# Kernel optimization log

Hardware: AMD Instinct MI355X
Metric: run time of the kernel (lower is better)

The kernel has to match this reference:

```python
import math
import jax
import jax.numpy as jnp
from jax import lax
import numpy as np


D_MODEL = 1024
BATCH = 4
SEQ = 4096
DEPTH = 2
DEC_BATCH = 2
DEC_SEQ = 16384

GRID_W = 64
PLE_DIM = 256
D_FF = 2816
QBLK = 128
NORM_EPS = 1e-6
ROPE_THETA = 10000.0
NEG_INF = -1e30

HA = 8
Q_RANK = 256
KV_RANK = 128
NOPE_A = 64
ROPE_A = 32
V_A = 64
QK_A = NOPE_A + ROPE_A

HD = 64
DIL_PAIRS = ((128, 1), (512, 4), (2048, 16))
N_GROUPS_B = 3
HPG_B = 4
N_HEADS_B = N_GROUPS_B * HPG_B
T5_BUCKETS = 32
T5_MAX_DIST = 1024

HC = 8
KVC = 2
GC = HC // KVC

N_BRANCH = 3
A_COLS = Q_RANK + KV_RANK + ROPE_A
B_COLS = 3 * N_HEADS_B * HD
C_COLS = (HC + 2 * KVC) * HD
IN_COLS = A_COLS + B_COLS + C_COLS


def rmsnorm(x, g):
    xf = x.astype(jnp.float32)
    y = xf * lax.rsqrt(jnp.mean(xf * xf, axis=-1, keepdims=True) + NORM_EPS)
    return (y * g.astype(jnp.float32)).astype(x.dtype)


def swiglu(x, w_in, w_out):
    a, b = jnp.split(x @ w_in, 2, axis=-1)
    return (jax.nn.silu(a) * b) @ w_out


def rope(x, pos):
    half = x.shape[-1] // 2
    freqs = (ROPE_THETA ** (-np.arange(half) / half)).astype(np.float32)
    ang = pos.astype(jnp.float32)[:, None] * jnp.asarray(freqs)[None, :]
    cos = jnp.cos(ang)[:, None, :].astype(x.dtype)
    sin = jnp.sin(ang)[:, None, :].astype(x.dtype)
    x1, x2 = x[..., :half], x[..., half:]
    return jnp.concatenate([x1 * cos - x2 * sin, x1 * sin + x2 * cos], axis=-1)


def dense_attn(q, k, v, scale):
    B, S, Hk, G, dk = q.shape
    nq = S // QBLK
    qb = q.reshape(B, nq, QBLK, Hk, G, dk).transpose(1, 0, 2, 3, 4, 5)

    def one_block(qi):
        s = jnp.einsum('bqhgd,bkhd->bhgqk', qi, k).astype(jnp.float32) * scale
        p = jax.nn.softmax(s, axis=-1).astype(v.dtype)
        return jnp.einsum('bhgqk,bkhd->bqhgd', p, v)

    o = lax.map(one_block, qb)
    return o.transpose(1, 0, 2, 3, 4, 5).reshape(B, S, Hk, G, v.shape[-1])


def t5_bucket(rel):
    nb = T5_BUCKETS // 2
    max_exact = nb // 2
    n = np.abs(rel)
    large = max_exact + (np.log(np.maximum(n, 1) / max_exact) / math.log(T5_MAX_DIST / max_exact) * (nb - max_exact)).astype(np.int32)
    large = np.minimum(large, nb - 1)
    return (rel > 0).astype(np.int32) * nb + np.where(n < max_exact, n, large).astype(np.int32)


def local_attn(q, k, v, bias, R):
    N, L, H, dh = q.shape
    nb = -(-L // R)
    Lp = nb * R
    qp = jnp.pad(q, ((0, 0), (0, Lp - L), (0, 0), (0, 0))).reshape(N, nb, R, H, dh)
    kpad = ((0, 0), (R, Lp - L + R), (0, 0), (0, 0))
    kb = jnp.pad(k, kpad).reshape(N, nb + 2, R, H, dh)
    vb = jnp.pad(v, kpad).reshape(N, nb + 2, R, H, dh)
    kw = jnp.concatenate([kb[:, :-2], kb[:, 1:-1], kb[:, 2:]], axis=2)
    vw = jnp.concatenate([vb[:, :-2], vb[:, 1:-1], vb[:, 2:]], axis=2)
    qpos = np.arange(Lp).reshape(nb, R)[:, :, None]
    kpos = (np.arange(nb)[:, None] * R - R + np.arange(3 * R)[None, :])[:, None, :]
    valid = (np.abs(kpos - qpos) <= R) & (kpos >= 0) & (kpos < L)
    s = jnp.einsum('nbqhd,nbkhd->nbhqk', qp, kw).astype(jnp.float32) * (dh ** -0.5) + bias
    s = jnp.where(jnp.asarray(valid)[None, :, None], s, NEG_INF)
    lse = jax.nn.logsumexp(s, axis=-1)
    p = jnp.exp(s - lse[..., None]).astype(v.dtype)
    o = jnp.einsum('nbhqk,nbkhd->nbqhd', p, vw).reshape(N, Lp, H, dh)[:, :L]
    lse = lse.transpose(0, 1, 3, 2).reshape(N, Lp, H)[:, :L]
    return o, lse


def dilated_group(q, k, v, tab, window, dil):
    B, S, H, dh = q.shape
    R = window // (2 * dil)
    L = S // dil

    def split(t):
        return t.reshape(B, L, dil, H, dh).transpose(0, 2, 1, 3, 4).reshape(B * dil, L, H, dh)

    qi = np.arange(R)[:, None]
    kj = np.arange(3 * R)[None, :]
    bucket = t5_bucket((kj - R - qi) * dil)
    bias = jnp.transpose(tab[bucket], (2, 0, 1)).astype(jnp.float32)
    o, lse = local_attn(split(q), split(k), split(v), bias, R)
    o = o.reshape(B, dil, L, H, dh).transpose(0, 2, 1, 3, 4).reshape(B, S, H, dh)
    lse = lse.reshape(B, dil, L, H).transpose(0, 2, 1, 3).reshape(B, S, H)
    return o, lse


def mla_mixer(a_in, pos, g_cq, g_ckv, w_uq, w_ukv, g_q, g_k):
    B, S, _ = a_in.shape
    c_q = rmsnorm(a_in[..., :Q_RANK], g_cq)
    c_kv = rmsnorm(a_in[..., Q_RANK:Q_RANK + KV_RANK], g_ckv)
    k_rope = a_in[..., Q_RANK + KV_RANK:][:, :, None, :]
    q = (c_q @ w_uq).reshape(B, S, HA, QK_A)
    kv = (c_kv @ w_ukv).reshape(B, S, HA, NOPE_A + V_A)
    q_nope = rmsnorm(q[..., :NOPE_A], g_q[:NOPE_A])
    q_rope = rope(rmsnorm(q[..., NOPE_A:], g_q[NOPE_A:]), pos)
    k_nope = rmsnorm(kv[..., :NOPE_A], g_k[:NOPE_A])
    k_rope = rope(rmsnorm(k_rope, g_k[NOPE_A:]), pos)
    q = jnp.concatenate([q_nope, q_rope], axis=-1)
    k = jnp.concatenate([k_nope, jnp.broadcast_to(k_rope, (B, S, HA, ROPE_A))], axis=-1)
    v = kv[..., NOPE_A:]
    o = dense_attn(q[:, :, :, None, :], k, v, QK_A ** -0.5)
    return o.reshape(B, S, HA * V_A)


def dilated_mixer(b_in, g_q, g_k, rel_bias):
    B, S, _ = b_in.shape
    qkv = b_in.reshape(B, S, 3, N_GROUPS_B, HPG_B, HD)
    q = rmsnorm(qkv[:, :, 0], g_q)
    k = rmsnorm(qkv[:, :, 1], g_k)
    v = qkv[:, :, 2]
    outs = []
    lses = []
    for g, (window, dil) in enumerate(DIL_PAIRS):
        tab = rel_bias[:, g * HPG_B:(g + 1) * HPG_B]
        o, l = dilated_group(q[:, :, g], k[:, :, g], v[:, :, g], tab, window, dil)
        outs.append(o)
        lses.append(l)
    outs = jnp.stack(outs, axis=0)
    lses = jnp.stack(lses, axis=0)
    alpha = jax.nn.softmax(lses, axis=0).astype(outs.dtype)
    o = jnp.sum(alpha[..., None] * outs, axis=0)
    return o.reshape(B, S, HPG_B * HD)


def axial_rope(t, row_pos, col_pos):
    h = t.shape[-1] // 2
    return jnp.concatenate([rope(t[..., :h], row_pos), rope(t[..., h:], col_pos)], axis=-1)


def axial_gqa_mixer(c_in, row_pos, col_pos, g_q, g_k):
    B, S, _ = c_in.shape
    q = c_in[..., :HC * HD].reshape(B, S, HC, HD)
    k = c_in[..., HC * HD:(HC + KVC) * HD].reshape(B, S, KVC, HD)
    v = c_in[..., (HC + KVC) * HD:].reshape(B, S, KVC, HD)
    q = axial_rope(rmsnorm(q, g_q), row_pos, col_pos)
    k = axial_rope(rmsnorm(k, g_k), row_pos, col_pos)
    o = dense_attn(q.reshape(B, S, KVC, GC, HD), k, v, HD ** -0.5)
    return o.reshape(B, S, HC * HD)


def _layer(x, pe, W, i, pos, row_pos, col_pos):
    B, S, _ = x.shape
    x = x + 0.5 * swiglu(rmsnorm(x, W['g_ffn1'][i]), W['w_ffn1_in'][i], W['w_ffn1_out'][i])
    u = rmsnorm(x, W['g_mix'][i])
    proj = u @ W['w_in'][i]
    a_in = proj[..., :A_COLS]
    b_in = proj[..., A_COLS:A_COLS + B_COLS]
    c_in = proj[..., A_COLS + B_COLS:]
    o_a = mla_mixer(a_in, pos, W['g_cq'][i], W['g_ckv'][i], W['w_uq'][i], W['w_ukv'][i], W['g_qa'][i], W['g_ka'][i])
    o_b = dilated_mixer(b_in, W['g_qb'][i], W['g_kb'][i], W['rel_bias'])
    o_c = axial_gqa_mixer(c_in, row_pos, col_pos, W['g_qc'][i], W['g_kc'][i])
    gates = jax.nn.sigmoid(u @ W['w_gate'][i] + W['b_gate'][i]).reshape(B, S, N_BRANCH, D_MODEL)
    merged = (gates[:, :, 0] * (o_a @ W['w_oa'][i])
              + gates[:, :, 1] * (o_b @ W['w_ob'][i])
              + gates[:, :, 2] * (o_c @ W['w_oc'][i]))
    x = x + merged @ W['w_out'][i]
    x = x + 0.5 * swiglu(rmsnorm(x, W['g_ffn2'][i]), W['w_ffn2_in'][i], W['w_ffn2_out'][i])
    g = jax.nn.sigmoid(rmsnorm(x, W['g_ple'][i]) @ W['w_pg'][i])
    return x + g * (pe @ W['w_ple'][i])


def _trunk(x, p, W):
    S = x.shape[1]
    rows = S // GRID_W
    pos = jnp.arange(S, dtype=jnp.int32)
    row_pos = jnp.repeat(jnp.arange(rows, dtype=jnp.int32), GRID_W)
    col_pos = pos % GRID_W
    for i in range(DEPTH):
        x = _layer(x, p[i], W, i, pos, row_pos, col_pos)
    return x


def setup_inputs(seed: int = 0) -> dict:
    key = jax.random.key(seed)
    keys = jax.random.split(key, 32)
    cnt = [0]

    def nk():
        k = keys[cnt[0]]
        cnt[0] += 1
        return k

    def nrm(shape, fan_in):
        return jax.random.normal(nk(), shape, jnp.float32) * (fan_in ** -0.5)

    def gain(shape):
        return 1.0 + 0.05 * jax.random.normal(nk(), shape, jnp.float32)

    L = DEPTH
    return {
        'x_prompt': jax.random.normal(nk(), (BATCH, SEQ, D_MODEL), jnp.float32),
        'x_sample': jax.random.normal(nk(), (DEC_BATCH, DEC_SEQ, D_MODEL), jnp.float32),
        'p_prompt': jax.random.normal(nk(), (DEPTH, BATCH, SEQ, PLE_DIM), jnp.float32),
        'p_sample': jax.random.normal(nk(), (DEPTH, DEC_BATCH, DEC_SEQ, PLE_DIM), jnp.float32),
        'g_ffn1': gain((L, D_MODEL)),
        'w_ffn1_in': nrm((L, D_MODEL, 2 * D_FF), D_MODEL),
        'w_ffn1_out': nrm((L, D_FF, D_MODEL), D_FF),
        'g_mix': gain((L, D_MODEL)),
        'w_in': nrm((L, D_MODEL, IN_COLS), D_MODEL),
        'g_cq': gain((L, Q_RANK)),
        'g_ckv': gain((L, KV_RANK)),
        'w_uq': nrm((L, Q_RANK, HA * QK_A), Q_RANK),
        'w_ukv': nrm((L, KV_RANK, HA * (NOPE_A + V_A)), KV_RANK),
        'g_qa': gain((L, QK_A)),
        'g_ka': gain((L, QK_A)),
        'g_qb': gain((L, HD)),
        'g_kb': gain((L, HD)),
        'rel_bias': 0.5 * jax.random.normal(nk(), (T5_BUCKETS, N_HEADS_B), jnp.float32),
        'g_qc': gain((L, HD)),
        'g_kc': gain((L, HD)),
        'w_gate': nrm((L, D_MODEL, N_BRANCH * D_MODEL), D_MODEL),
        'b_gate': 0.1 * jax.random.normal(nk(), (L, N_BRANCH * D_MODEL), jnp.float32),
        'w_oa': nrm((L, HA * V_A, D_MODEL), HA * V_A),
        'w_ob': nrm((L, HPG_B * HD, D_MODEL), HPG_B * HD),
        'w_oc': nrm((L, HC * HD, D_MODEL), HC * HD),
        'w_out': nrm((L, D_MODEL, D_MODEL), D_MODEL),
        'g_ffn2': gain((L, D_MODEL)),
        'w_ffn2_in': nrm((L, D_MODEL, 2 * D_FF), D_MODEL),
        'w_ffn2_out': nrm((L, D_FF, D_MODEL), D_FF),
        'g_ple': gain((L, D_MODEL)),
        'w_pg': nrm((L, D_MODEL, D_MODEL), D_MODEL),
        'w_ple': nrm((L, PLE_DIM, D_MODEL), PLE_DIM),
    }


def reference(x_prompt, x_sample, p_prompt, p_sample, g_ffn1, w_ffn1_in, w_ffn1_out, g_mix, w_in,
              g_cq, g_ckv, w_uq, w_ukv, g_qa, g_ka, g_qb, g_kb, rel_bias, g_qc, g_kc,
              w_gate, b_gate, w_oa, w_ob, w_oc, w_out, g_ffn2, w_ffn2_in, w_ffn2_out,
              g_ple, w_pg, w_ple):
    W = dict(g_ffn1=g_ffn1, w_ffn1_in=w_ffn1_in, w_ffn1_out=w_ffn1_out, g_mix=g_mix, w_in=w_in,
             g_cq=g_cq, g_ckv=g_ckv, w_uq=w_uq, w_ukv=w_ukv, g_qa=g_qa, g_ka=g_ka,
             g_qb=g_qb, g_kb=g_kb, rel_bias=rel_bias, g_qc=g_qc, g_kc=g_kc,
# ... rest of the reference not shown
```

## Files before the change

### kernel.hip

```cpp
#include <hip/hip_runtime.h>
#include <hip/hip_cooperative_groups.h>
#include <stdint.h>
#include <cstdio>
namespace cg = cooperative_groups;

typedef unsigned short bf16_t;
typedef short bf16x8 __attribute__((ext_vector_type(8)));
typedef float f32x16 __attribute__((ext_vector_type(16)));
typedef float f32x4 __attribute__((ext_vector_type(4)));
typedef float f32x2 __attribute__((ext_vector_type(2)));
typedef unsigned u32x4 __attribute__((ext_vector_type(4)));
typedef unsigned u32x2 __attribute__((ext_vector_type(2)));
typedef __bf16 bf16x2_t __attribute__((ext_vector_type(2)));
#define DI __device__ __forceinline__
#define MFMA(a, b, c) __builtin_amdgcn_mfma_f32_32x32x16_bf16((a), (b), (c), 0, 0, 0)

constexpr int TC = 16384;
constexpr int DM = 1024;
constexpr int DFF = 2816;
constexpr float EPS = 1e-6f;
constexpr float LOG2E = 1.4426950408889634f;
constexpr float LN2 = 0.6931471805599453f;
constexpr int NTHREADS = 256;

constexpr size_t W_FFN1_IN = 0;
constexpr size_t W_FFN1_OUT = W_FFN1_IN + (size_t)5632 * 1024;
constexpr size_t W_IN = W_FFN1_OUT + (size_t)1024 * 2816;
constexpr size_t W_GATE = W_IN + (size_t)3584 * 1024;
constexpr size_t W_UQ = W_GATE + (size_t)3072 * 1024;
constexpr size_t W_UKV = W_UQ + (size_t)768 * 256;
constexpr size_t W_OA = W_UKV + (size_t)1024 * 128;
constexpr size_t W_OB = W_OA + (size_t)1024 * 512;
constexpr size_t W_OC = W_OB + (size_t)1024 * 256;
constexpr size_t W_OUT = W_OC + (size_t)1024 * 512;
constexpr size_t W_FFN2_IN = W_OUT + (size_t)1024 * 1024;
constexpr size_t W_FFN2_OUT = W_FFN2_IN + (size_t)5632 * 1024;
constexpr size_t W_PG = W_FFN2_OUT + (size_t)1024 * 2816;
constexpr size_t W_PLE = W_PG + (size_t)1024 * 1024;
constexpr size_t W_LAYER = W_PLE + (size_t)1024 * 256;

constexpr size_t AL(size_t x) { return (x + 255) & ~(size_t)255; }
constexpr size_t OFF_W = 0;
constexpr size_t OFF_BAR = AL(OFF_W + 2 * W_LAYER * 2);
constexpr size_t OFF_ROPE = AL(OFF_BAR + 16384);
constexpr size_t OFF_BIAS = AL(OFF_ROPE + (size_t)16384 * 16 * 8);
constexpr size_t OFF_SS = AL(OFF_BIAS + 12 * 132 * 4);
constexpr size_t OFF_XB = AL(OFF_SS + (size_t)3 * 6 * TC * 4);
constexpr size_t OFF_PEB = AL(OFF_XB + (size_t)TC * 1024 * 2);
constexpr size_t OFF_BIG = AL(OFF_PEB + (size_t)2 * TC * 256 * 2);
constexpr size_t OFF_ACT = OFF_BIG;
constexpr size_t OFF_CQ = OFF_BIG;
constexpr size_t OFF_CKV = AL(OFF_CQ + (size_t)TC * 256 * 2);
constexpr size_t OFF_QA = AL(OFF_CKV + (size_t)TC * 128 * 2);
constexpr size_t OFF_KA = AL(OFF_QA + (size_t)TC * 768 * 2);
constexpr size_t OFF_VTA = AL(OFF_KA + (size_t)TC * 768 * 2);
constexpr size_t OFF_QB = AL(OFF_VTA + (size_t)TC * 512 * 2);
constexpr size_t OFF_KB = AL(OFF_QB + (size_t)TC * 768 * 2);
constexpr size_t OFF_VTB = AL(OFF_KB + (size_t)TC * 768 * 2);
constexpr size_t OFF_QC = AL(OFF_VTB + (size_t)TC * 768 * 2);
constexpr size_t OFF_KC = AL(OFF_QC + (size_t)TC * 512 * 2);
constexpr size_t OFF_VTC = AL(OFF_KC + (size_t)TC * 128 * 2);
constexpr size_t OFF_OA = AL(OFF_VTC + (size_t)TC * 128 * 2);
constexpr size_t OFF_OBG = AL(OFF_OA + (size_t)TC * 512 * 2);
constexpr size_t OFF_LSE = AL(OFF_OBG + (size_t)TC * 768 * 2);
constexpr size_t OFF_OB = AL(OFF_LSE + (size_t)TC * 12 * 4);
constexpr size_t OFF_OC = AL(OFF_OB + (size_t)TC * 256 * 2);
constexpr size_t OFF_MRG = AL(OFF_OC + (size_t)TC * 512 * 2);
constexpr size_t OFF_END = AL(OFF_MRG + (size_t)TC * 1024 * 2);
static_assert(OFF_END < (size_t)500 * 1024 * 1024, "workspace too large");
static_assert(OFF_ACT + (size_t)TC * DFF * 2 <= OFF_END, "act fits");

// ... 48 lines not shown
      const int nn = r * 4 + rq;
      dst[(size_t)(n0 + nn) * K + k0 + c] = f2bf(lds[nn * 65 + c]);
    }
    __syncthreads();
  }
}

template <int NJ> DI void zero_acc(f32x16 (&acc)[2][NJ]) {
#pragma unroll
  for (int i = 0; i < 2; ++i)
#pragma unroll
    for (int j = 0; j < NJ; ++j)
#pragma unroll
      for (int r = 0; r < 16; ++r) acc[i][j][r] = 0.f;
}

template <int NJ> DI void gemm_mainloop(const bf16_t* __restrict__ A, int lda, const bf16_t* __restrict__ Bt, int ldb, int K, f32x16 (&acc)[2][NJ], char* lds) {
  const int tid = tid_(), lane = tid & 63, w = tid >> 6, wm = w >> 1, wn = w & 1;
  const int lr = tid >> 3, lc = tid & 7;
  const bf16_t* ap = A + (size_t)lr * lda + lc * 8;
  const bf16_t* bp = Bt + (size_t)lr * ldb + lc * 8;
  const size_t astep = (size_t)32 * lda, bstep = (size_t)32 * ldb;
  constexpr int NB = 2 * NJ;
  u32x4 ra[4], rb[NB];
#pragma unroll
  for (int i = 0; i < 4; ++i) ra[i] = *(const u32x4*)(ap + i * astep);
#pragma unroll
  for (int i = 0; i < NB; ++i) rb[i] = *(const u32x4*)(bp + i * bstep);
  const int wofs = lr * LROW + lc * 16;
#pragma unroll
  for (int i = 0; i < 4; ++i) *(u32x4*)(lds + wofs + i * 32 * LROW) = ra[i];
#pragma unroll
  for (int i = 0; i < NB; ++i) *(u32x4*)(lds + STAGE_OP + wofs + i * 32 * LROW) = rb[i];
  __syncthreads();
  const int nk = K >> 6;
  const int a_rd = (wm * 64 + (lane & 31)) * LROW + (lane >> 5) * 16;
  const int b_rd = STAGE_OP + (wn * 32 * NJ + (lane & 31)) * LROW + (lane >> 5) * 16;
  for (int kt = 0; kt < nk; ++kt) {
    const char* st = lds + (kt & 1) * STAGE;
    const bool more = (kt + 1 < nk);
    if (more) {
      ap += 64; bp += 64;
#pragma unroll
      for (int i = 0; i < 4; ++i) ra[i] = *(const u32x4*)(ap + i * astep);
#pragma unroll
      for (int i = 0; i < NB; ++i) rb[i] = *(const u32x4*)(bp + i * bstep);
    }
#pragma unroll
    for (int ks = 0; ks < 4; ++ks) {
      const bf16x8 a0 = *(const bf16x8*)(st + a_rd + ks * 32);
      const bf16x8 a1 = *(const bf16x8*)(st + a_rd + 32 * LROW + ks * 32);
#pragma unroll
      for (int j = 0; j < NJ; ++j) {
        const bf16x8 b = *(const bf16x8*)(st + b_rd + j * 32 * LROW + ks * 32);
        acc[0][j] = MFMA(a0, b, acc[0][j]);
        acc[1][j] = MFMA(a1, b, acc[1][j]);
      }
    }
    if (more) {
      char* sn = lds + ((kt + 1) & 1) * STAGE;
#pragma unroll
      for (int i = 0; i < 4; ++i) *(u32x4*)(sn + wofs + i * 32 * LROW) = ra[i];
#pragma unroll
      for (int i = 0; i < NB; ++i) *(u32x4*)(sn + STAGE_OP + wofs + i * 32 * LROW) = rb[i];
    }
    __syncthreads();
  }
}

template <int NJ> DI void acc_to_lds(const f32x16 (&acc)[2][NJ], float* cl) {
  const int tid = tid_(), lane = tid & 63, w = tid >> 6, wm = w >> 1, wn = w & 1, h = lane >> 5, c = lane & 31;
#pragma unroll
  for (int i = 0; i < 2; ++i)
#pragma unroll
    for (int j = 0; j < NJ; ++j)
#pragma unroll
      for (int r = 0; r < 16; ++r) {
        const int row = wm * 64 + i * 32 + (r & 3) + 8 * (r >> 2) + 4 * h;
        cl[row * CLD + wn * 32 * NJ + j * 32 + c] = acc[i][j][r];
      }
}

DI void resid_epilogue(float* __restrict__ x, bf16_t* __restrict__ xb, float* __restrict__ ssn, int mt, int nt, const float* cl, float scale) {
  const int tid = tid_(), c4 = (tid & 31) * 4, r0 = tid >> 5;
#pragma unroll 4
  for (int it = 0; it < 16; ++it) {
    const int row = r0 + 8 * it;
    const f32x4 c = *(const f32x4*)(cl + row * CLD + c4);
    const size_t gi = (size_t)(mt * 128 + row) * DM + nt * 128 + c4;
    f32x4 xv = *(const f32x4*)(x + gi);
    xv = xv + scale * c;
    *(f32x4*)(x + gi) = xv;
    u32x2 p; p.x = pk2(xv[0], xv[1]); p.y = pk2(xv[2], xv[3]);
    *(u32x2*)(xb + gi) = p;
    float s = xv[0] * xv[0] + xv[1] * xv[1] + xv[2] * xv[2] + xv[3] * xv[3];
    s += __shfl_xor(s, 16); s += __shfl_xor(s, 8); s += __shfl_xor(s, 4); s += __shfl_xor(s, 2); s += __shfl_xor(s, 1);
    if ((tid & 31) == 0) atomicAdd(ssn + mt * 128 + row, s);
  }
}

#define XB_TMO      128
#define XB_XCNT(j)  (256  + 64 * (j))
#define XB_XSUB(j)  (1280 + 64 * (j))
#define XB_XGEN(j)  (2304 + 64 * (j))
#define XB_TOP      3328
#define XB_TOPGEN   3392
#define XCD_BAR_WORDS 3456
#define XB_SPIN_CAP (1u << 22)
#define LAS __attribute__((address_space(3)))
DI unsigned xb_ld(unsigned* p)              { return __hip_atomic_load(p, __ATOMIC_RELAXED, __HIP_MEMORY_SCOPE_AGENT); }
DI unsigned xb_add(unsigned* p, unsigned v) { return __hip_atomic_fetch_add(p, v, __ATOMIC_RELAXED, __HIP_MEMORY_SCOPE_AGENT); }
DI unsigned xb_xcc_id() { return (unsigned)__builtin_amdgcn_s_getreg((3 << 11) | 20) & 0xFu; }
#define XB_SPIN(cond, bar) do { unsigned _sp = 0; while (cond) { __builtin_amdgcn_s_sleep(1); \
    if ((++_sp & 255u) == 0u) { if (xb_ld(&(bar)[XB_TMO])) break; if (_sp > XB_SPIN_CAP) { atomicAdd(&(bar)[XB_TMO], 1u); break; } } } } while (0)
struct XcdBarrier { unsigned* bar; unsigned x; volatile LAS unsigned* st; };
DI XcdBarrier xcd_barrier_post(unsigned* bar, volatile LAS unsigned* st) {
  XcdBarrier b; b.bar = bar; b.x = xb_xcc_id(); b.st = st;
  if (threadIdx.x == 0) (void)xb_add(&bar[XB_XCNT(b.x)], 1u);
  return b;
}
// ... 34 lines not shown
      XB_SPIN(xb_ld(&bar[XB_XGEN(b.x)]) == gen, bar);
      __builtin_amdgcn_fence(__ATOMIC_ACQUIRE, "agent");
      asm volatile("s_waitcnt vmcnt(0)" ::: "memory");
    }
  }
  __syncthreads();
}

struct Ctx {
  const Params* p;
  int chunk, layer;
  int S, sshift;
  float* x;
  const float* xin;
  const float* pe0; size_t pe_ls;
  char* ws;
  char* lds;
};
DI bf16_t* wsb(const Ctx& c, size_t off) { return (bf16_t*)(c.ws + off); }
DI float* ss_site(const Ctx& c, int layer, int site) { return (float*)(c.ws + OFF_SS) + ((size_t)layer * 6 + site) * TC; }
DI const bf16_t* wgt(const Ctx& c, size_t off) { return (const bf16_t*)(c.ws + OFF_W) + (size_t)c.layer * W_LAYER + off; }
DI const float* inl(const Ctx& c, int idx, size_t per_layer) { return c.p->in[idx] + (size_t)c.layer * per_layer; }

DI void phase_ffn_in(const Ctx& c, size_t woff, int site) {
  const bf16_t* A = wsb(c, OFF_XB);
  const bf16_t* Bt = wgt(c, woff);
  bf16_t* act = wsb(c, OFF_ACT);
  const float* ss = ss_site(c, c.layer, site);
  float* cl = (float*)c.lds; float* rr = (float*)(c.lds + OFF_RR);
  const int tid = tid_();
  for (int t = blockIdx.x; t < 128 * 44; t += gridDim.x) {
    const int mt = t / 44, nt = t - mt * 44;
    f32x16 acc[2][2]; zero_acc<2>(acc);
    gemm_mainloop<2>(A + (size_t)mt * 128 * DM, DM, Bt + (size_t)nt * 128 * DM, DM, DM, acc, c.lds);
    acc_to_lds<2>(acc, cl);
    if (tid < 128) rr[tid] = rsqrtf(ss[mt * 128 + tid] * (1.0f / DM) + EPS);
    __syncthreads();
    const int c4 = (tid & 15) * 4, r0 = tid >> 4;
#pragma unroll 2
    for (int it = 0; it < 8; ++it) {
      const int row = r0 + 16 * it;
      const float r = rr[row];
      const f32x4 a = *(const f32x4*)(cl + row * CLD + c4);
      const f32x4 b = *(const f32x4*)(cl + row * CLD + 64 + c4);
      float o[4];
#pragma unroll
      for (int e = 0; e < 4; ++e) { const float av = a[e] * r, bv = b[e] * r; o[e] = av * sigmoidf_(av) * bv; }
      u32x2 pq; pq.x = pk2(o[0], o[1]); pq.y = pk2(o[2], o[3]);
      *(u32x2*)(act + (size_t)(mt * 128 + row) * DFF + nt * 64 + c4) = pq;
    }
    __syncthreads();
  }
}

DI void phase_resid_gemm(const Ctx& c, const bf16_t* A, int K, size_t woff, float scale, float* ssn) {
  const bf16_t* Bt = wgt(c, woff);
  bf16_t* xb = wsb(c, OFF_XB);
  float* cl = (float*)c.lds;
  for (int t = blockIdx.x; t < 128 * 8; t += gridDim.x) {
    const int mt = t >> 3, nt = t & 7;
    f32x16 acc[2][2]; zero_acc<2>(acc);
    gemm_mainloop<2>(A + (size_t)mt * 128 * K, K, Bt + (size_t)nt * 128 * K, K, K, acc, c.lds);
    acc_to_lds<2>(acc, cl);
    __syncthreads();
    resid_epilogue(c.x, xb, ssn, mt, nt, cl, scale);
    __syncthreads();
  }
}

DI void load_slot(const float* cl, int row, int col0, float (&v)[64]) {
#pragma unroll
  for (int q = 0; q < 16; ++q) { const f32x4 t = *(const f32x4*)(cl + row * CLD + col0 + q * 4); v[4 * q] = t[0]; v[4 * q + 1] = t[1]; v[4 * q + 2] = t[2]; v[4 * q + 3] = t[3]; }
}
template <int N> DI void store_bf16(bf16_t* dst, const float* v) {
#pragma unroll
  for (int q = 0; q < N / 8; ++q) { u32x4 p; p.x = pk2(v[8 * q], v[8 * q + 1]); p.y = pk2(v[8 * q + 2], v[8 * q + 3]); p.z = pk2(v[8 * q + 4], v[8 * q + 5]); p.w = pk2(v[8 * q + 6], v[8 * q + 7]); *(u32x4*)(dst + 8 * q) = p; }
}
template <int N> DI void rmsnorm_inplace(float* v, const float* __restrict__ g) {
  float s = 0.f;
#pragma unroll
  for (int i = 0; i < N; ++i) s += v[i] * v[i];
  const float r = rsqrtf(s * (1.0f / N) + EPS);
#pragma unroll
  for (int i = 0; i < N; ++i) v[i] = v[i] * r * g[i];
}
DI void rope32(float* v, const f32x2* __restrict__ tab  ) {
#pragma unroll
  for (int i = 0; i < 16; ++i) { const f32x2 cs = tab[i]; const float x1 = v[i], x2 = v[i + 16]; v[i] = x1 * cs.x - x2 * cs.y; v[i + 16] = x1 * cs.y + x2 * cs.x; }
// ... 11 lines not shown
    for (int rr_ = 0; rr_ < 4; ++rr_) {
      float t[16];
#pragma unroll
      for (int a = 0; a < 16; ++a) t[a] = v[4 * a + rr_];
      store_bf16<16>(dst_row + rr_ * L + (p0 >> 2), t);
    }
  } else {
#pragma unroll
    for (int rr_ = 0; rr_ < 16; ++rr_) {
      u32x2 p; p.x = pk2(v[rr_], v[16 + rr_]); p.y = pk2(v[32 + rr_], v[48 + rr_]);
      *(u32x2*)(dst_row + rr_ * L + (p0 >> 4)) = p;
    }
  }
}

DI void phase_proj(const Ctx& c) {
  const bf16_t* A = wsb(c, OFF_XB);
  const bf16_t* Bt = wgt(c, W_IN);
  const float* ss = ss_site(c, c.layer, 1);
  float* ss_cq = ss_site(c, c.layer, 4);
  float* ss_ckv = ss_site(c, c.layer, 5);
  float* cl = (float*)c.lds; float* rr = (float*)(c.lds + OFF_RR);
  const f32x2* rope = (const f32x2*)(c.ws + OFF_ROPE);
  const int tid = tid_(), half = tid >> 7, u = tid & 127;
  const int S = c.S, sshift = c.sshift;
  for (int t = blockIdx.x; t < 128 * 28; t += gridDim.x) {
    const int mt = t / 28, nt = t - mt * 28;
    f32x16 acc[2][2]; zero_acc<2>(acc);
    gemm_mainloop<2>(A + (size_t)mt * 128 * DM, DM, Bt + (size_t)nt * 128 * DM, DM, DM, acc, c.lds);
    acc_to_lds<2>(acc, cl);
    if (tid < 128) rr[tid] = rsqrtf(ss[mt * 128 + tid] * (1.0f / DM) + EPS);
    __syncthreads();
    const int slot = nt * 2 + half, col0 = half * 64;
    const int tl0 = mt * 128, seq = tl0 >> sshift, pos0 = tl0 & (S - 1);
    const bool is_vb = (slot >= 31 && slot < 43), is_vc = (slot == 53 || slot == 54);
    if (is_vb) {
      const int hb = slot - 31, dsh = 2 * (hb >> 2);
      bf16_t* dst = wsb(c, OFF_VTB) + ((size_t)(seq * 12 + hb) * 64 + (u & 63)) * S;
      vt_write(cl, rr, col0, u, dst, dsh, S >> dsh, pos0);
    } else if (is_vc) {
      const int hv = slot - 53;
      bf16_t* dst = wsb(c, OFF_VTC) + ((size_t)(seq * 2 + hv) * 64 + (u & 63)) * S;
      vt_write(cl, rr, col0, u, dst, 0, S, pos0);
    } else if (slot < 55) {
      const int row = u, tl = tl0 + row, pos = pos0 + row;
      const float r = rr[row];
      float v[64];
      load_slot(cl, row, col0, v);
#pragma unroll
      for (int i = 0; i < 64; ++i) v[i] *= r;
      if (slot < 6) {
        float s = 0.f;
#pragma unroll
        for (int i = 0; i < 64; ++i) s += v[i] * v[i];
        if (slot < 4) { store_bf16<64>(wsb(c, OFF_CQ) + (size_t)tl * 256 + slot * 64, v); atomicAdd(ss_cq + tl, s); }
        else { store_bf16<64>(wsb(c, OFF_CKV) + (size_t)tl * 128 + (slot - 4) * 64, v); atomicAdd(ss_ckv + tl, s); }
      } else if (slot == 6) {
        rmsnorm_inplace<32>(v, inl(c, 14, 96) + 64);
        rope32(v, rope + (size_t)pos * 16);
        bf16_t* dst = wsb(c, OFF_KA) + ((size_t)(seq * 8) * S + pos) * 96 + 64;
#pragma unroll
        for (int hh = 0; hh < 8; ++hh) store_bf16<32>(dst + (size_t)hh * S * 96, v);
      } else if (slot < 31) {
        const bool isq = slot < 19;
        const int hb = isq ? slot - 7 : slot - 19, dsh = 2 * (hb >> 2), L = S >> dsh;
        rmsnorm_inplace<64>(v, inl(c, isq ? 15 : 16, 64));
        const int srow = (pos & ((1 << dsh) - 1)) * L + (pos >> dsh);
        bf16_t* dst = wsb(c, isq ? OFF_QB : OFF_KB) + ((size_t)(seq * 12 + hb) * S + srow) * 64;
        store_bf16<64>(dst, v);
      } else {
        const bool isq = slot < 51;
        rmsnorm_inplace<64>(v, inl(c, isq ? 18 : 19, 64));
        rope32(v, rope + (size_t)(pos >> 6) * 16);
        rope32(v + 32, rope + (size_t)(pos & 63) * 16);
        bf16_t* dst = isq ? wsb(c, OFF_QC) + ((size_t)(seq * 8 + (slot - 43)) * S + pos) * 64
                          : wsb(c, OFF_KC) + ((size_t)(seq * 2 + (slot - 51)) * S + pos) * 64;
        store_bf16<64>(dst, v);
      }
    }
    __syncthreads();
  }
}

DI void phase_mlaup(const Ctx& c) {
  const float* ss_cq = ss_site(c, c.layer, 4);
  const float* ss_ckv = ss_site(c, c.layer, 5);
  float* cl = (float*)c.lds; float* rr = (float*)(c.lds + OFF_RR);
  const f32x2* rope = (const f32x2*)(c.ws + OFF_ROPE);
  const int tid = tid_(), half = tid >> 7, u = tid & 127;
  const int S = c.S, sshift = c.sshift;
  for (int t = blockIdx.x; t < 128 * 14; t += gridDim.x) {
    const int mt = t / 14, nt = t - mt * 14;
    const bool isq = nt < 6;
    f32x16 acc[2][2]; zero_acc<2>(acc);
    if (isq) gemm_mainloop<2>(wsb(c, OFF_CQ) + (size_t)mt * 128 * 256, 256, wgt(c, W_UQ) + (size_t)nt * 128 * 256, 256, 256, acc, c.lds);
    else gemm_mainloop<2>(wsb(c, OFF_CKV) + (size_t)mt * 128 * 128, 128, wgt(c, W_UKV) + (size_t)(nt - 6) * 128 * 128, 128, 128, acc, c.lds);
    acc_to_lds<2>(acc, cl);
    if (tid < 128) rr[tid] = isq ? rsqrtf(ss_cq[mt * 128 + tid] * (1.0f / 256) + EPS) : rsqrtf(ss_ckv[mt * 128 + tid] * (1.0f / 128) + EPS);
    __syncthreads();
    const int col0 = half * 64;
    const int tl0 = mt * 128, seq = tl0 >> sshift, pos0 = tl0 & (S - 1);
    if (!isq && nt >= 10) {
      const int hv = (nt - 10) * 2 + half;
      bf16_t* dst = wsb(c, OFF_VTA) + ((size_t)(seq * 8 + hv) * 64 + (u & 63)) * S;
      vt_write(cl, rr, col0, u, dst, 0, S, pos0);
    } else {
      const int row = u, pos = pos0 + row;
      const float r = rr[row];
      float v[64];
      load_slot(cl, row, col0, v);
#pragma unroll
      for (int i = 0; i < 64; ++i) v[i] *= r;
      if (isq && nt < 4) {
        const int hh = nt * 2 + half;
        rmsnorm_inplace<64>(v, inl(c, 13, 96));
        store_bf16<64>(wsb(c, OFF_QA) + ((size_t)(seq * 8 + hh) * S + pos) * 96, v);
      } else if (isq) {
        const int h0 = ((nt - 4) * 2 + half) * 2;
        rmsnorm_inplace<32>(v, inl(c, 13, 96) + 64);
        rmsnorm_inplace<32>(v + 32, inl(c, 13, 96) + 64);
// ... 208 lines not shown
    const float inv = 1.0f / (w0 + w1 + w2);
    w0 *= inv; w1 *= inv; w2 *= inv;
    const u32x4 a = *(const u32x4*)(obg + (size_t)tl * 768 + j * 64 + d8 * 8);
    const u32x4 b = *(const u32x4*)(obg + (size_t)tl * 768 + (4 + j) * 64 + d8 * 8);
    const u32x4 d = *(const u32x4*)(obg + (size_t)tl * 768 + (8 + j) * 64 + d8 * 8);
    u32x4 r;
#pragma unroll
    for (int e = 0; e < 4; ++e) {
      const float lo = w0 * __uint_as_float(a[e] << 16) + w1 * __uint_as_float(b[e] << 16) + w2 * __uint_as_float(d[e] << 16);
      const float hi = w0 * __uint_as_float(a[e] & 0xffff0000u) + w1 * __uint_as_float(b[e] & 0xffff0000u) + w2 * __uint_as_float(d[e] & 0xffff0000u);
      r[e] = pk2(lo, hi);
    }
    *(u32x4*)(ob + (size_t)tl * 256 + j * 64 + d8 * 8) = r;
  }
}

DI void phase_merge(const Ctx& c) {
  const bf16_t* xb = wsb(c, OFF_XB);
  const float* ss = ss_site(c, c.layer, 1);
  const float* bgate = inl(c, 21, 3072);
  bf16_t* mrg = wsb(c, OFF_MRG);
  float* cl = (float*)c.lds; float* rr = (float*)(c.lds + OFF_RR);
  const int tid = tid_(), lane = tid & 63, w = tid >> 6, wm = w >> 1, wn = w & 1, h = lane >> 5, cc = lane & 31;
  for (int t = blockIdx.x; t < 128 * 16; t += gridDim.x) {
    const int mt = t >> 4, nt = t & 15;
    __syncthreads();
    if (tid < 128) rr[tid] = rsqrtf(ss[mt * 128 + tid] * (1.0f / DM) + EPS);
    f32x16 macc[2][1]; zero_acc<1>(macc);
#pragma unroll 1
    for (int k = 0; k < 3; ++k) {
      f32x16 gacc[2][1]; zero_acc<1>(gacc);
      gemm_mainloop<1>(xb + (size_t)mt * 128 * DM, DM, wgt(c, W_GATE) + (size_t)(k * 1024 + nt * 64) * DM, DM, DM, gacc, c.lds);
      const float bv = bgate[k * 1024 + nt * 64 + wn * 32 + cc];
#pragma unroll
      for (int i = 0; i < 2; ++i)
#pragma unroll
        for (int r = 0; r < 16; ++r) {
          const float rv = rr[wm * 64 + i * 32 + (r & 3) + 8 * (r >> 2) + 4 * h];
          gacc[i][0][r] = sigmoidf_(gacc[i][0][r] * rv + bv);
        }
      f32x16 acc[2][1]; zero_acc<1>(acc);
      const int Kk = (k == 1) ? 256 : 512;
      const bf16_t* Ao = wsb(c, k == 0 ? OFF_OA : (k == 1 ? OFF_OB : OFF_OC));
      const bf16_t* Wo = wgt(c, k == 0 ? W_OA : (k == 1 ? W_OB : W_OC));
      gemm_mainloop<1>(Ao + (size_t)mt * 128 * Kk, Kk, Wo + (size_t)nt * 64 * Kk, Kk, Kk, acc, c.lds);
#pragma unroll
      for (int i = 0; i < 2; ++i)
#pragma unroll
        for (int r = 0; r < 16; ++r) macc[i][0][r] += gacc[i][0][r] * acc[i][0][r];
    }
    acc_to_lds<1>(macc, cl);
    __syncthreads();
    const int c4 = (tid & 15) * 4, r0 = tid >> 4;
#pragma unroll 4
    for (int it = 0; it < 8; ++it) {
      const int row = r0 + 16 * it;
      const f32x4 v = *(const f32x4*)(cl + row * CLD + c4);
      u32x2 p; p.x = pk2(v[0], v[1]); p.y = pk2(v[2], v[3]);
      *(u32x2*)(mrg + (size_t)(mt * 128 + row) * DM + nt * 64 + c4) = p;
    }
    __syncthreads();
  }
}

DI void phase_ple(const Ctx& c) {
  const bf16_t* xb = wsb(c, OFF_XB);
  const float* ss = ss_site(c, c.layer, 3);
  float* ssn = ss_site(c, c.layer + 1, 0);
  const bf16_t* peb = wsb(c, OFF_PEB) + (size_t)c.layer * TC * 256;
  float* cl = (float*)c.lds; float* rr = (float*)(c.lds + OFF_RR);
  const int tid = tid_(), lane = tid & 63, w = tid >> 6, wm = w >> 1, h = lane >> 5;
  for (int t = blockIdx.x; t < 128 * 8; t += gridDim.x) {
    const int mt = t >> 3, nt = t & 7;
    if (tid < 128) rr[tid] = rsqrtf(ss[mt * 128 + tid] * (1.0f / DM) + EPS);
    f32x16 g[2][2]; zero_acc<2>(g);
    gemm_mainloop<2>(xb + (size_t)mt * 128 * DM, DM, wgt(c, W_PG) + (size_t)nt * 128 * DM, DM, DM, g, c.lds);
#pragma unroll
    for (int i = 0; i < 2; ++i)
#pragma unroll
      for (int r = 0; r < 16; ++r) {
        const float rv = rr[wm * 64 + i * 32 + (r & 3) + 8 * (r >> 2) + 4 * h];
        g[i][0][r] = sigmoidf_(g[i][0][r] * rv);
        g[i][1][r] = sigmoidf_(g[i][1][r] * rv);
      }
    f32x16 acc[2][2]; zero_acc<2>(acc);
    gemm_mainloop<2>(peb + (size_t)mt * 128 * 256, 256, wgt(c, W_PLE) + (size_t)nt * 128 * 256, 256, 256, acc, c.lds);
#pragma unroll
    for (int i = 0; i < 2; ++i)
#pragma unroll
      for (int j = 0; j < 2; ++j)
#pragma unroll
        for (int r = 0; r < 16; ++r) acc[i][j][r] *= g[i][j][r];
    acc_to_lds<2>(acc, cl);
    __syncthreads();
    resid_epilogue(c.x, wsb(c, OFF_XB), ssn, mt, nt, cl, 1.0f);
    __syncthreads();
  }
}

DI void phase_prologue(const Params& p, char* lds) {
  float* tl = (float*)lds;
  bf16_t* W = (bf16_t*)(p.ws + OFF_W);
  int rot = 0;
  for (int L = 0; L < 2; ++L) {
    bf16_t* wl = W + (size_t)L * W_LAYER;
    transpose_mat(p.in[5] + (size_t)L * 1024 * 5632, 5632, wl + W_FFN1_IN, 5632, 1024, p.in[4] + L * 1024, 1, tl, rot); rot += 88 * 16;
    transpose_mat(p.in[6] + (size_t)L * 2816 * 1024, 1024, wl + W_FFN1_OUT, 1024, 2816, nullptr, 0, tl, rot); rot += 16 * 44;
    transpose_mat(p.in[8] + (size_t)L * 1024 * 3488, 3488, wl + W_IN, 3584, 1024, p.in[7] + L * 1024, 2, tl, rot); rot += 56 * 16;
    transpose_mat(p.in[20] + (size_t)L * 1024 * 3072, 3072, wl + W_GATE, 3072, 1024, p.in[7] + L * 1024, 0, tl, rot); rot += 48 * 16;
    transpose_mat(p.in[11] + (size_t)L * 256 * 768, 768, wl + W_UQ, 768, 256, p.in[9] + L * 256, 3, tl, rot); rot += 12 * 4;
    transpose_mat(p.in[12] + (size_t)L * 128 * 1024, 1024, wl + W_UKV, 1024, 128, p.in[10] + L * 128, 4, tl, rot); rot += 16 * 2;
    transpose_mat(p.in[22] + (size_t)L * 512 * 1024, 1024, wl + W_OA, 1024, 512, nullptr, 0, tl, rot); rot += 16 * 8;
    transpose_mat(p.in[23] + (size_t)L * 256 * 1024, 1024, wl + W_OB, 1024, 256, nullptr, 0, tl, rot); rot += 16 * 4;
    transpose_mat(p.in[24] + (size_t)L * 512 * 1024, 1024, wl + W_OC, 1024, 512, nullptr, 0, tl, rot); rot += 16 * 8;
    transpose_mat(p.in[25] + (size_t)L * 1024 * 1024, 1024, wl + W_OUT, 1024, 1024, nullptr, 0, tl, rot); rot += 16 * 16;
    transpose_mat(p.in[27] + (size_t)L * 1024 * 5632, 5632, wl + W_FFN2_IN, 5632, 1024, p.in[26] + L * 1024, 1, tl, rot); rot += 88 * 16;
    transpose_mat(p.in[28] + (size_t)L * 2816 * 1024, 1024, wl + W_FFN2_OUT, 1024, 2816, nullptr, 0, tl, rot); rot += 16 * 44;
    transpose_mat(p.in[30] + (size_t)L * 1024 * 1024, 1024, wl + W_PG, 1024, 1024, p.in[29] + L * 1024, 0, tl, rot); rot += 16 * 16;
// ... 67 lines not shown
#define GSYNC() xcd_barrier(xb)
#endif
#define REP(n) for (int rep_ = 0; rep_ < ((DUP == (n) || (DUP == 100 && ((n) == 2 || (n) == 10))) ? 2 : 1); ++rep_)
__global__ void __launch_bounds__(NTHREADS, 2) mega_kernel(Params p) {
  extern __shared__ __attribute__((aligned(16))) char lds[];
  cg::grid_group grid = cg::this_grid();
  volatile LAS unsigned* xst = (volatile LAS unsigned*)(lds + OFF_RR + 512);
  if (threadIdx.x == 0) { xst[0] = 0u; xst[1] = 0u; }
  __syncthreads();
  const XcdBarrier xb = xcd_barrier_post((unsigned*)(p.ws + OFF_BAR), xst);
  REP(0) { if (PH(0)) phase_prologue(p, lds); grid.sync(); }
  for (int chunk = 0; chunk < 3; ++chunk) {
    Ctx c;
    c.p = &p; c.chunk = chunk; c.layer = 0; c.ws = p.ws; c.lds = lds;
    c.S = chunk == 0 ? 4096 : 16384; c.sshift = chunk == 0 ? 12 : 14;
    c.x = p.out + (size_t)chunk * TC * DM;
    c.xin = chunk == 0 ? p.in[0] : p.in[1] + (size_t)(chunk - 1) * TC * DM;
    c.pe0 = chunk == 0 ? p.in[2] : p.in[3] + (size_t)(chunk - 1) * TC * 256;
    c.pe_ls = chunk == 0 ? (size_t)TC * 256 : (size_t)2 * TC * 256;
    REP(1) { if (PH(1)) phase_init(c); GSYNC(); }
#pragma unroll 1
    for (int layer = 0; layer < 2; ++layer) {
      c.layer = layer;
      REP(2) { if (PH(2)) phase_ffn_in(c, W_FFN1_IN, 0); GSYNC(); }
      REP(3) { if (PH(3)) phase_resid_gemm(c, wsb(c, OFF_ACT), DFF, W_FFN1_OUT, 0.5f, ss_site(c, layer, 1)); GSYNC(); }
      REP(4) { if (PH(4)) phase_proj(c); GSYNC(); }
      REP(5) { if (PH(5)) phase_mlaup(c); GSYNC(); }
      REP(6) { if (PH(6)) phase_attn(c); GSYNC(); }
      REP(7) { if (PH(7)) phase_combine(c); GSYNC(); }
      REP(8) { if (PH(8)) phase_merge(c); GSYNC(); }
      REP(9) { if (PH(9)) phase_resid_gemm(c, wsb(c, OFF_MRG), DM, W_OUT, 1.0f, ss_site(c, layer, 2)); GSYNC(); }
      REP(10) { if (PH(10)) phase_ffn_in(c, W_FFN2_IN, 2); GSYNC(); }
      REP(11) { if (PH(11)) phase_resid_gemm(c, wsb(c, OFF_ACT), DFF, W_FFN2_OUT, 0.5f, ss_site(c, layer, 3)); GSYNC(); }
      REP(12) { if (PH(12)) phase_ple(c); GSYNC(); }
    }
  }
}

extern "C" void kernel_launch(void* const* d_in, const int* in_sizes, int n_in, void* d_out, int out_size, void* d_ws, size_t ws_size, hipStream_t stream) {
  static int grid_blocks = 0;
  if (!grid_blocks) {
    int dev = 0, cus = 0, per_cu = 0;
    hipGetDevice(&dev);
    hipDeviceGetAttribute(&cus, hipDeviceAttributeMultiprocessorCount, dev);
    hipFuncSetAttribute((const void*)mega_kernel, hipFuncAttributeMaxDynamicSharedMemorySize, LDS_BYTES);
    hipOccupancyMaxActiveBlocksPerMultiprocessor(&per_cu, mega_kernel, NTHREADS, LDS_BYTES);
    if (per_cu > 2) per_cu = 2;
    if (per_cu < 1) per_cu = 1;
    grid_blocks = cus * per_cu;
  }
  Params p{};
  for (int i = 0; i < 32; ++i) p.in[i] = (const float*)d_in[i];
  p.out = (float*)d_out;
  p.ws = (char*)d_ws;
  hipMemsetAsync((char*)d_ws + OFF_BAR, 0, 16384, stream);
// ... 5 lines not shown
```

Measured before the change: 19.04 ms.

## Deepen GEMM prefetch, XCD-aware tile mapping, narrower PLE tiles, split rope stores

```diff
diff --git a/kernel.hip b/kernel.hip
--- a/kernel.hip
+++ b/kernel.hip
@@ -46,7 +46,8 @@
 constexpr size_t OFF_BIAS = AL(OFF_ROPE + (size_t)16384 * 16 * 8);
 constexpr size_t OFF_SS = AL(OFF_BIAS + 12 * 132 * 4);
 constexpr size_t OFF_XB = AL(OFF_SS + (size_t)3 * 6 * TC * 4);
-constexpr size_t OFF_PEB = AL(OFF_XB + (size_t)TC * 1024 * 2);
+constexpr size_t OFF_XB2 = AL(OFF_XB + (size_t)TC * 1024 * 2);
+constexpr size_t OFF_PEB = AL(OFF_XB2 + (size_t)TC * 1024 * 2);
 constexpr size_t OFF_BIG = AL(OFF_PEB + (size_t)2 * TC * 256 * 2);
 constexpr size_t OFF_ACT = OFF_BIG;
 constexpr size_t OFF_CQ = OFF_BIG;
@@ -141,50 +142,40 @@
   const bf16_t* bp = Bt + (size_t)lr * ldb + lc * 8;
   const size_t astep = (size_t)32 * lda, bstep = (size_t)32 * ldb;
   constexpr int NB = 2 * NJ;
-  u32x4 ra[4], rb[NB];
-#pragma unroll
-  for (int i = 0; i < 4; ++i) ra[i] = *(const u32x4*)(ap + i * astep);
-#pragma unroll
-  for (int i = 0; i < NB; ++i) rb[i] = *(const u32x4*)(bp + i * bstep);
+  u32x4 ra0[4], rb0[NB], ra1[4], rb1[NB];
   const int wofs = lr * LROW + lc * 16;
-#pragma unroll
-  for (int i = 0; i < 4; ++i) *(u32x4*)(lds + wofs + i * 32 * LROW) = ra[i];
-#pragma unroll
-  for (int i = 0; i < NB; ++i) *(u32x4*)(lds + STAGE_OP + wofs + i * 32 * LROW) = rb[i];
+  const int a_rd = (wm * 64 + (lane & 31)) * LROW + (lane >> 5) * 16;
+  const int b_rd = STAGE_OP + (wn * 32 * NJ + (lane & 31)) * LROW + (lane >> 5) * 16;
+#define GL_(RA, RB) { _Pragma("unroll") for (int i = 0; i < 4; ++i) RA[i] = *(const u32x4*)(ap + i * astep); \
+                      _Pragma("unroll") for (int i = 0; i < NB; ++i) RB[i] = *(const u32x4*)(bp + i * bstep); ap += 64; bp += 64; }
+#define LS_(RA, RB, ST) { char* sn_ = lds + (ST) * STAGE; \
+                      _Pragma("unroll") for (int i = 0; i < 4; ++i) *(u32x4*)(sn_ + wofs + i * 32 * LROW) = RA[i]; \
+                      _Pragma("unroll") for (int i = 0; i < NB; ++i) *(u32x4*)(sn_ + STAGE_OP + wofs + i * 32 * LROW) = RB[i]; }
+#define MM_(ST) { const char* st_ = lds + (ST) * STAGE; \
+    _Pragma("unroll") for (int ks = 0; ks < 4; ++ks) { \
+      const bf16x8 a0 = *(const bf16x8*)(st_ + a_rd + ks * 32); \
+      const bf16x8 a1 = *(const bf16x8*)(st_ + a_rd + 32 * LROW + ks * 32); \
+      _Pragma("unroll") for (int j = 0; j < NJ; ++j) { \
+        const bf16x8 b = *(const bf16x8*)(st_ + b_rd + j * 32 * LROW + ks * 32); \
+        acc[0][j] = MFMA(a0, b, acc[0][j]); acc[1][j] = MFMA(a1, b, acc[1][j]); } } }
+  GL_(ra0, rb0);
+  GL_(ra1, rb1);
+  LS_(ra0, rb0, 0);
   __syncthreads();
   const int nk = K >> 6;
-  const int a_rd = (wm * 64 + (lane & 31)) * LROW + (lane >> 5) * 16;
-  const int b_rd = STAGE_OP + (wn * 32 * NJ + (lane & 31)) * LROW + (lane >> 5) * 16;
-  for (int kt = 0; kt < nk; ++kt) {
-    const char* st = lds + (kt & 1) * STAGE;
-    const bool more = (kt + 1 < nk);
-    if (more) {
-      ap += 64; bp += 64;
-#pragma unroll
-      for (int i = 0; i < 4; ++i) ra[i] = *(const u32x4*)(ap + i * astep);
-#pragma unroll
-      for (int i = 0; i < NB; ++i) rb[i] = *(const u32x4*)(bp + i * bstep);
-    }
-#pragma unroll
-    for (int ks = 0; ks < 4; ++ks) {
-      const bf16x8 a0 = *(const bf16x8*)(st + a_rd + ks * 32);
-      const bf16x8 a1 = *(const bf16x8*)(st + a_rd + 32 * LROW + ks * 32);
-#pragma unroll
-      for (int j = 0; j < NJ; ++j) {
-        const bf16x8 b = *(const bf16x8*)(st + b_rd + j * 32 * LROW + ks * 32);
-        acc[0][j] = MFMA(a0, b, acc[0][j]);
-        acc[1][j] = MFMA(a1, b, acc[1][j]);
-      }
-    }
-    if (more) {
-      char* sn = lds + ((kt + 1) & 1) * STAGE;
-#pragma unroll
-      for (int i = 0; i < 4; ++i) *(u32x4*)(sn + wofs + i * 32 * LROW) = ra[i];
-#pragma unroll
-      for (int i = 0; i < NB; ++i) *(u32x4*)(sn + STAGE_OP + wofs + i * 32 * LROW) = rb[i];
-    }
-    __syncthreads();
-  }
+  for (int kt = 0; kt < nk; kt += 2) {
+    if (kt + 2 < nk) GL_(ra0, rb0);
+    MM_(0);
+    LS_(ra1, rb1, 1);
+    __syncthreads();
+    if (kt + 3 < nk) GL_(ra1, rb1);
+    MM_(1);
+    if (kt + 2 < nk) LS_(ra0, rb0, 0);
+    __syncthreads();
+  }
+#undef GL_
+#undef LS_
+#undef MM_
 }
 
 template <int NJ> DI void acc_to_lds(const f32x16 (&acc)[2][NJ], float* cl) {
@@ -200,21 +191,23 @@
       }
 }
 
-DI void resid_epilogue(float* __restrict__ x, bf16_t* __restrict__ xb, float* __restrict__ ssn, int mt, int nt, const float* cl, float scale) {
-  const int tid = tid_(), c4 = (tid & 31) * 4, r0 = tid >> 5;
+template <int NJ> DI void resid_epilogue(float* __restrict__ x, bf16_t* __restrict__ xb, float* __restrict__ ssn, int mt, int nt, const float* cl, float scale) {
+  constexpr int LPR = 16 * NJ, RPP = 256 / LPR, NP = 128 / RPP;
+  const int tid = tid_(), c4 = (tid & (LPR - 1)) * 4, r0 = tid / LPR;
 #pragma unroll 4
-  for (int it = 0; it < 16; ++it) {
-    const int row = r0 + 8 * it;
+  for (int it = 0; it < NP; ++it) {
+    const int row = r0 + RPP * it;
     const f32x4 c = *(const f32x4*)(cl + row * CLD + c4);
-    const size_t gi = (size_t)(mt * 128 + row) * DM + nt * 128 + c4;
+    const size_t gi = (size_t)(mt * 128 + row) * DM + nt * (64 * NJ) + c4;
     f32x4 xv = *(const f32x4*)(x + gi);
     xv = xv + scale * c;
     *(f32x4*)(x + gi) = xv;
     u32x2 p; p.x = pk2(xv[0], xv[1]); p.y = pk2(xv[2], xv[3]);
     *(u32x2*)(xb + gi) = p;
-    float s = xv[0] * xv[0] + xv[1] * xv[1] + xv[2] * xv[2] + xv[3] * xv[3];
-    s += __shfl_xor(s, 16); s += __shfl_xor(s, 8); s += __shfl_xor(s, 4); s += __shfl_xor(s, 2); s += __shfl_xor(s, 1);
-    if ((tid & 31) == 0) atomicAdd(ssn + mt * 128 + row, s);
+    float s_ = xv[0] * xv[0] + xv[1] * xv[1] + xv[2] * xv[2] + xv[3] * xv[3];
+    if (NJ == 2) s_ += __shfl_xor(s_, 16);
+    s_ += __shfl_xor(s_, 8); s_ += __shfl_xor(s_, 4); s_ += __shfl_xor(s_, 2); s_ += __shfl_xor(s_, 1);
+    if ((tid & (LPR - 1)) == 0) atomicAdd(ssn + mt * 128 + row, s_);
   }
 }
 
@@ -295,15 +288,15 @@
 DI const bf16_t* wgt(const Ctx& c, size_t off) { return (const bf16_t*)(c.ws + OFF_W) + (size_t)c.layer * W_LAYER + off; }
 DI const float* inl(const Ctx& c, int idx, size_t per_layer) { return c.p->in[idx] + (size_t)c.layer * per_layer; }
 
-DI void phase_ffn_in(const Ctx& c, size_t woff, int site) {
-  const bf16_t* A = wsb(c, OFF_XB);
+DI void phase_ffn_in(const Ctx& c, const bf16_t* A, size_t woff, int site) {
   const bf16_t* Bt = wgt(c, woff);
   bf16_t* act = wsb(c, OFF_ACT);
   const float* ss = ss_site(c, c.layer, site);
   float* cl = (float*)c.lds; float* rr = (float*)(c.lds + OFF_RR);
   const int tid = tid_();
-  for (int t = blockIdx.x; t < 128 * 44; t += gridDim.x) {
-    const int mt = t / 44, nt = t - mt * 44;
+  const int xcd_ = blockIdx.x & 7, slot_ = blockIdx.x >> 3, nslot_ = gridDim.x >> 3;
+  for (int j_ = slot_; j_ < 16 * 44; j_ += nslot_) {
+    const int mt = xcd_ * 16 + (j_ & 15), nt = j_ >> 4;
     f32x16 acc[2][2]; zero_acc<2>(acc);
     gemm_mainloop<2>(A + (size_t)mt * 128 * DM, DM, Bt + (size_t)nt * 128 * DM, DM, DM, acc, c.lds);
     acc_to_lds<2>(acc, cl);
@@ -330,13 +323,14 @@
   const bf16_t* Bt = wgt(c, woff);
   bf16_t* xb = wsb(c, OFF_XB);
   float* cl = (float*)c.lds;
-  for (int t = blockIdx.x; t < 128 * 8; t += gridDim.x) {
-    const int mt = t >> 3, nt = t & 7;
+  const int xcd_ = blockIdx.x & 7, slot_ = blockIdx.x >> 3, nslot_ = gridDim.x >> 3;
+  for (int j_ = slot_; j_ < 16 * 8; j_ += nslot_) {
+    const int mt = xcd_ * 16 + (j_ & 15), nt = j_ >> 4;
     f32x16 acc[2][2]; zero_acc<2>(acc);
     gemm_mainloop<2>(A + (size_t)mt * 128 * K, K, Bt + (size_t)nt * 128 * K, K, K, acc, c.lds);
     acc_to_lds<2>(acc, cl);
     __syncthreads();
-    resid_epilogue(c.x, xb, ssn, mt, nt, cl, scale);
+    resid_epilogue<2>(c.x, xb, ssn, mt, nt, cl, scale);
     __syncthreads();
   }
 }
@@ -394,13 +388,15 @@
   float* ss_ckv = ss_site(c, c.layer, 5);
   float* cl = (float*)c.lds; float* rr = (float*)(c.lds + OFF_RR);
   const f32x2* rope = (const f32x2*)(c.ws + OFF_ROPE);
-  const int tid = tid_(), half = tid >> 7, u = tid & 127;
+  const int tid0 = tid_();
   const int S = c.S, sshift = c.sshift;
-  for (int t = blockIdx.x; t < 128 * 28; t += gridDim.x) {
-    const int mt = t / 28, nt = t - mt * 28;
+  const int xcd_ = blockIdx.x & 7, slot_ = blockIdx.x >> 3, nslot_ = gridDim.x >> 3;
+  for (int j_ = slot_; j_ < 16 * 28; j_ += nslot_) {
+    const int mt = xcd_ * 16 + (j_ & 15), nt = j_ >> 4;
     f32x16 acc[2][2]; zero_acc<2>(acc);
     gemm_mainloop<2>(A + (size_t)mt * 128 * DM, DM, Bt + (size_t)nt * 128 * DM, DM, DM, acc, c.lds);
     acc_to_lds<2>(acc, cl);
+    const int tid = tid_(), half = __builtin_amdgcn_readfirstlane(tid >> 7), u = tid & 127;
     if (tid < 128) rr[tid] = rsqrtf(ss[mt * 128 + tid] * (1.0f / DM) + EPS);
     __syncthreads();
     const int slot = nt * 2 + half, col0 = half * 64;
@@ -443,11 +439,14 @@
       } else {
         const bool isq = slot < 51;
         rmsnorm_inplace<64>(v, inl(c, isq ? 18 : 19, 64));
-        rope32(v, rope + (size_t)(pos >> 6) * 16);
-        rope32(v + 32, rope + (size_t)(pos & 63) * 16);
         bf16_t* dst = isq ? wsb(c, OFF_QC) + ((size_t)(seq * 8 + (slot - 43)) * S + pos) * 64
                           : wsb(c, OFF_KC) + ((size_t)(seq * 2 + (slot - 51)) * S + pos) * 64;
-        store_bf16<64>(dst, v);
+        asm volatile("" ::: "memory");
+        rope32(v, rope + (size_t)(pos >> 6) * 16);
+        store_bf16<32>(dst, v);
+        asm volatile("" ::: "memory");
+        rope32(v + 32, rope + (size_t)(pos & 63) * 16);
+        store_bf16<32>(dst + 32, v + 32);
       }
     }
     __syncthreads();
@@ -459,15 +458,17 @@
   const float* ss_ckv = ss_site(c, c.layer, 5);
   float* cl = (float*)c.lds; float* rr = (float*)(c.lds + OFF_RR);
   const f32x2* rope = (const f32x2*)(c.ws + OFF_ROPE);
-  const int tid = tid_(), half = tid >> 7, u = tid & 127;
+  const int tid0 = tid_();
   const int S = c.S, sshift = c.sshift;
-  for (int t = blockIdx.x; t < 128 * 14; t += gridDim.x) {
-    const int mt = t / 14, nt = t - mt * 14;
+  const int xcd_ = blockIdx.x & 7, slot_ = blockIdx.x >> 3, nslot_ = gridDim.x >> 3;
+  for (int j_ = slot_; j_ < 16 * 14; j_ += nslot_) {
+    const int mt = xcd_ * 16 + (j_ & 15), nt = j_ >> 4;
     const bool isq = nt < 6;
     f32x16 acc[2][2]; zero_acc<2>(acc);
     if (isq) gemm_mainloop<2>(wsb(c, OFF_CQ) + (size_t)mt * 128 * 256, 256, wgt(c, W_UQ) + (size_t)nt * 128 * 256, 256, 256, acc, c.lds);
     else gemm_mainloop<2>(wsb(c, OFF_CKV) + (size_t)mt * 128 * 128, 128, wgt(c, W_UKV) + (size_t)(nt - 6) * 128 * 128, 128, 128, acc, c.lds);
     acc_to_lds<2>(acc, cl);
+    const int tid = tid_(), half = __builtin_amdgcn_readfirstlane(tid >> 7), u = tid & 127;
     if (tid < 128) rr[tid] = isq ? rsqrtf(ss_cq[mt * 128 + tid] * (1.0f / 256) + EPS) : rsqrtf(ss_ckv[mt * 128 + tid] * (1.0f / 128) + EPS);
     __syncthreads();
     const int col0 = half * 64;
@@ -722,8 +723,9 @@
   bf16_t* mrg = wsb(c, OFF_MRG);
   float* cl = (float*)c.lds; float* rr = (float*)(c.lds + OFF_RR);
   const int tid = tid_(), lane = tid & 63, w = tid >> 6, wm = w >> 1, wn = w & 1, h = lane >> 5, cc = lane & 31;
-  for (int t = blockIdx.x; t < 128 * 16; t += gridDim.x) {
-    const int mt = t >> 4, nt = t & 15;
+  const int xcd_ = blockIdx.x & 7, slot_ = blockIdx.x >> 3, nslot_ = gridDim.x >> 3;
+  for (int j_ = slot_; j_ < 16 * 16; j_ += nslot_) {
+    const int mt = xcd_ * 16 + (j_ & 15), nt = j_ >> 4;
     __syncthreads();
     if (tid < 128) rr[tid] = rsqrtf(ss[mt * 128 + tid] * (1.0f / DM) + EPS);
     f32x16 macc[2][1]; zero_acc<1>(macc);
@@ -770,30 +772,28 @@
   const bf16_t* peb = wsb(c, OFF_PEB) + (size_t)c.layer * TC * 256;
   float* cl = (float*)c.lds; float* rr = (float*)(c.lds + OFF_RR);
   const int tid = tid_(), lane = tid & 63, w = tid >> 6, wm = w >> 1, h = lane >> 5;
-  for (int t = blockIdx.x; t < 128 * 8; t += gridDim.x) {
-    const int mt = t >> 3, nt = t & 7;
+  const int xcd_ = blockIdx.x & 7, slot_ = blockIdx.x >> 3, nslot_ = gridDim.x >> 3;
+  for (int j_ = slot_; j_ < 16 * 16; j_ += nslot_) {
+    const int mt = xcd_ * 16 + (j_ & 15), nt = j_ >> 4;
     if (tid < 128) rr[tid] = rsqrtf(ss[mt * 128 + tid] * (1.0f / DM) + EPS);
-    f32x16 g[2][2]; zero_acc<2>(g);
-    gemm_mainloop<2>(xb + (size_t)mt * 128 * DM, DM, wgt(c, W_PG) + (size_t)nt * 128 * DM, DM, DM, g, c.lds);
+    f32x16 g[2][1]; zero_acc<1>(g);
+    gemm_mainloop<1>(xb + (size_t)mt * 128 * DM, DM, wgt(c, W_PG) + (size_t)nt * 64 * DM, DM, DM, g, c.lds);
 #pragma unroll
     for (int i = 0; i < 2; ++i)
 #pragma unroll
       for (int r = 0; r < 16; ++r) {
         const float rv = rr[wm * 64 + i * 32 + (r & 3) + 8 * (r >> 2) + 4 * h];
         g[i][0][r] = sigmoidf_(g[i][0][r] * rv);
-        g[i][1][r] = sigmoidf_(g[i][1][r] * rv);
       }
-    f32x16 acc[2][2]; zero_acc<2>(acc);
-    gemm_mainloop<2>(peb + (size_t)mt * 128 * 256, 256, wgt(c, W_PLE) + (size_t)nt * 128 * 256, 256, 256, acc, c.lds);
+    f32x16 acc[2][1]; zero_acc<1>(acc);
+    gemm_mainloop<1>(peb + (size_t)mt * 128 * 256, 256, wgt(c, W_PLE) + (size_t)nt * 64 * 256, 256, 256, acc, c.lds);
 #pragma unroll
     for (int i = 0; i < 2; ++i)
 #pragma unroll
-      for (int j = 0; j < 2; ++j)
-#pragma unroll
-        for (int r = 0; r < 16; ++r) acc[i][j][r] *= g[i][j][r];
-    acc_to_lds<2>(acc, cl);
-    __syncthreads();
-    resid_epilogue(c.x, wsb(c, OFF_XB), ssn, mt, nt, cl, 1.0f);
+      for (int r = 0; r < 16; ++r) acc[i][0][r] *= g[i][0][r];
+    acc_to_lds<1>(acc, cl);
+    __syncthreads();
+    resid_epilogue<1>(c.x, wsb(c, OFF_XB2), ssn, mt, nt, cl, 1.0f);
     __syncthreads();
   }
 }
@@ -907,7 +907,7 @@
 #pragma unroll 1
     for (int layer = 0; layer < 2; ++layer) {
       c.layer = layer;
-      REP(2) { if (PH(2)) phase_ffn_in(c, W_FFN1_IN, 0); GSYNC(); }
+      REP(2) { if (PH(2)) phase_ffn_in(c, wsb(c, layer == 0 ? OFF_XB : OFF_XB2), W_FFN1_IN, 0); GSYNC(); }
       REP(3) { if (PH(3)) phase_resid_gemm(c, wsb(c, OFF_ACT), DFF, W_FFN1_OUT, 0.5f, ss_site(c, layer, 1)); GSYNC(); }
       REP(4) { if (PH(4)) phase_proj(c); GSYNC(); }
       REP(5) { if (PH(5)) phase_mlaup(c); GSYNC(); }
@@ -915,7 +915,7 @@
       REP(7) { if (PH(7)) phase_combine(c); GSYNC(); }
       REP(8) { if (PH(8)) phase_merge(c); GSYNC(); }
       REP(9) { if (PH(9)) phase_resid_gemm(c, wsb(c, OFF_MRG), DM, W_OUT, 1.0f, ss_site(c, layer, 2)); GSYNC(); }
-      REP(10) { if (PH(10)) phase_ffn_in(c, W_FFN2_IN, 2); GSYNC(); }
+      REP(10) { if (PH(10)) phase_ffn_in(c, wsb(c, OFF_XB), W_FFN2_IN, 2); GSYNC(); }
       REP(11) { if (PH(11)) phase_resid_gemm(c, wsb(c, OFF_ACT), DFF, W_FFN2_OUT, 0.5f, ss_site(c, layer, 3)); GSYNC(); }
       REP(12) { if (PH(12)) phase_ple(c); GSYNC(); }
     }
```

After: 18.61 ms. -2.3%, faster.
